# Performance work log

Hardware: AMD Instinct MI355X
Metric: run time of the kernel (lower is better)

The kernel has to match this reference:

```python
import math
import jax, jax.numpy as jnp
from jax import lax
import numpy as np


D_MODEL = 1024
BATCH = 2
SEQ = 8192
DEPTH = 4

GRID_W = 64
CTX_LEN = 256
EPS = 1e-6

DN_H = 4
DN_DK = 128
DN_DV = 128
SHORT_CONV = 3
GLA_H = 4
GLA_DK = 64
GLA_DV = 128
GLA_RANK = 16
GLA_TAU = 16.0
CHUNK = 64
REC_SIZES = (DN_H * DN_DK, DN_H * DN_DK, DN_H * DN_DV, DN_H * DN_DV, 2 * DN_H, 2 * DN_H,
             GLA_H * GLA_DK, GLA_H * GLA_DK, GLA_H * GLA_DV, GLA_H * GLA_DV, 2 * GLA_RANK)
REC_IN = sum(REC_SIZES)
REC_MIX = DN_H * DN_DV + GLA_H * GLA_DV

ATT_H = 8
ATT_KVH = 2
ATT_G = ATT_H // ATT_KVH
ATT_HD = 128
ATT_QKV = (ATT_H + 2 * ATT_KVH) * ATT_HD
Q_BLOCK = 128
ROPE_THETA = 10000.0
ROPE_PAIRS = ATT_HD // 4

D_FF = 2816
FFN_CONV = 3


def _rms(x):
    xf = x.astype(jnp.float32)
    return (xf * lax.rsqrt(jnp.mean(xf * xf, axis=-1, keepdims=True) + EPS)).astype(x.dtype)


def _l2n(x):
    return x * lax.rsqrt(jnp.sum(x * x, axis=-1, keepdims=True) + EPS)


def _modulate(h, shift, scale):
    return h * (1.0 + scale) + shift


def _ada(cond, w, b):
    m = (jax.nn.silu(cond) @ w + b)[:, None, :]
    return jnp.split(m, 6, axis=-1)


def _dwconv(x, w):
    K = w.shape[0]
    p = K // 2
    T = x.shape[1]
    xp = jnp.pad(x, ((0, 0), (p, p), (0, 0)))
    out = xp[:, 0:T] * w[0]
    for i in range(1, K):
        out = out + xp[:, i:i + T] * w[i]
    return out


def _heads(a, n_heads):
    B, T, _ = a.shape
    return jnp.swapaxes(a.reshape(B, T, n_heads, -1), 1, 2)


def _tokens(a):
    B, H, T, hd = a.shape
    return jnp.swapaxes(a, 1, 2).reshape(B, T, H * hd)


def _identity(a):
    return a


def _reverse(a):
    return jnp.flip(a, axis=2)


def _delta_chunked(q, k, v, g, beta, s0):
    B, H, T, _ = q.shape
    dv = v.shape[-1]
    n = T // CHUNK
    q, k, v = (a.reshape(B, H, n, CHUNK, a.shape[-1]) for a in (q, k, v))
    g, beta = (a.reshape(B, H, n, CHUNK) for a in (g, beta))
    G = jnp.cumsum(g, axis=-1)
    incl = jnp.tril(jnp.ones((CHUNK, CHUNK), bool))
    decay = jnp.exp(jnp.where(incl, G[..., :, None] - G[..., None, :], -jnp.inf))
    kb = k * beta[..., None]
    A = jnp.tril(jnp.einsum('bhnid,bhnjd->bhnij', kb, k) * decay, -1)
    eye = jnp.eye(CHUNK, dtype=q.dtype)
    tinv = lax.linalg.triangular_solve(eye + A, jnp.broadcast_to(eye, A.shape),
                                       left_side=True, lower=True, unit_diagonal=True)
    u = tinv @ (v * beta[..., None])
    w = tinv @ (kb * jnp.exp(G)[..., None])
    intra = jnp.einsum('bhnid,bhnjd->bhnij', q, k) * decay
    q_dec = q * jnp.exp(G)[..., None]
    k_dec = k * jnp.exp(G[..., -1:] - G)[..., None]
    g_last = jnp.exp(G[..., -1])

    def step(S, xs):
        qd, kd, w_c, u_c, a_c, gl = xs
        v_new = u_c - w_c @ S
        o = qd @ S + a_c @ v_new
        return S * gl[..., None, None] + jnp.swapaxes(kd, -1, -2) @ v_new, o

    xs = tuple(jnp.moveaxis(a, 2, 0) for a in (q_dec, k_dec, w, u, intra, g_last))
    S, o = lax.scan(step, s0, xs)
    return jnp.moveaxis(o, 0, 2).reshape(B, H, T, dv), S


def _gla_chunked(q, k, v, log_a, s0):
    B, H, T, _ = q.shape
    dv = v.shape[-1]
    n = T // CHUNK
    q, k, v, log_a = (a.reshape(B, H, n, CHUNK, a.shape[-1]) for a in (q, k, v, log_a))
    b = jnp.cumsum(log_a, axis=3)
    b_mid = b[:, :, :, CHUNK // 2:CHUNK // 2 + 1]
    att = jnp.tril(jnp.einsum('bhnid,bhnjd->bhnij', q * jnp.exp(b - b_mid), k * jnp.exp(b_mid - b)))
    o_intra = att @ v
    q_inter = q * jnp.exp(b)
    k_state = k * jnp.exp(b[..., -1:, :] - b)
    a_last = jnp.exp(b[..., -1, :])

    def step(S, xs):
        qd, kd, vc, al = xs
        o = qd @ S
        return S * al[..., :, None] + jnp.swapaxes(kd, -1, -2) @ vc, o

    xs = tuple(jnp.moveaxis(a, 2, 0) for a in (q_inter, k_state, v, a_last))
    S, o_inter = lax.scan(step, s0, xs)
    o = o_intra + jnp.moveaxis(o_inter, 0, 2)
    return o.reshape(B, H, T, dv), S


def _bidir_scan(scan_fn, shared_c, dir_c, shared_l, dir_l, state_shape):
    out_c = 0.0
    out_l = 0.0
    for d in range(2):
        f = _identity if d == 0 else _reverse
        args_c = [f(a) for a in shared_c] + [f(a[d]) for a in dir_c]
        args_l = [f(a) for a in shared_l] + [f(a[d]) for a in dir_l]
        o_c, s_c = scan_fn(*args_c, jnp.zeros(state_shape, jnp.float32))
        o_l, _ = scan_fn(*args_l, s_c)
        out_c = out_c + f(o_c)
        out_l = out_l + f(o_l)
    return out_c, out_l


def _recurrent_mixer(h_c, h_l, w_in, conv_w, a_log, dt_bias, dn_norm, gla_w2, gla_b2, gla_norm, w_out):
    offs = np.cumsum(REC_SIZES)[:-1].tolist()
    f32 = jnp.float32

    def prep(h):
        B, T, _ = h.shape
        dq, dk, dv, dz, da, db, gq, gk, gv, gr, gg = jnp.split(h @ w_in, offs, axis=-1)
        qkv = jax.nn.silu(_dwconv(jnp.concatenate([dq, dk, dv], axis=-1), conv_w)).astype(f32)
        dq, dk, dv = jnp.split(qkv, [DN_H * DN_DK, 2 * DN_H * DN_DK], axis=-1)
        dq = _l2n(_heads(dq, DN_H)) * DN_DK ** -0.5
        dk = _l2n(_heads(dk, DN_H))
        dv = _heads(dv, DN_H)
        g = -jnp.exp(a_log) * jax.nn.softplus(da.astype(f32).reshape(B, T, 2, DN_H) + dt_bias)
        beta = jax.nn.sigmoid(db.astype(f32).reshape(B, T, 2, DN_H))
        g = jnp.transpose(g, (2, 0, 3, 1))
        beta = jnp.transpose(beta, (2, 0, 3, 1))
        gq = _heads(gq.astype(f32), GLA_H) * GLA_DK ** -0.5
        gk = _heads(gk.astype(f32), GLA_H)
        gv = _heads(gv.astype(f32), GLA_H)
        la = jnp.einsum('btdr,drk->dbtk', gg.astype(f32).reshape(B, T, 2, GLA_RANK), gla_w2) + gla_b2[:, None, None, :]
        la = jax.nn.log_sigmoid(la) / GLA_TAU
        la = jnp.transpose(la.reshape(2, B, T, GLA_H, GLA_DK), (0, 1, 3, 2, 4))
        return (dq, dk, dv), (g, beta), (gq, gk, gv), (la,), _heads(dz, DN_H), _heads(gr, GLA_H)

    dn_sc, dn_dc, gla_sc, gla_dc, z_c, r_c = prep(h_c)
    dn_sl, dn_dl, gla_sl, gla_dl, z_l, r_l = prep(h_l)
    B = h_l.shape[0]
    dn_c, dn_l = _bidir_scan(_delta_chunked, dn_sc, dn_dc, dn_sl, dn_dl, (B, DN_H, DN_DK, DN_DV))
    gla_c, gla_l = _bidir_scan(_gla_chunked, gla_sc, gla_dc, gla_sl, gla_dl, (B, GLA_H, GLA_DK, GLA_DV))

    def merge(dn, gla, z, r, dtype):
        dn = _rms(dn) * dn_norm * jax.nn.silu(z)
        gla = _rms(gla) * gla_norm * jax.nn.silu(r)
        return jnp.concatenate([_tokens(dn), _tokens(gla)], axis=-1).astype(dtype) @ w_out

    return merge(dn_c, gla_c, z_c, r_c, h_c.dtype), merge(dn_l, gla_l, z_l, r_l, h_l.dtype)


def _rope_half(x, ang):
    x1, x2 = jnp.split(x.astype(jnp.float32), 2, axis=-1)
    cos = jnp.cos(ang)[:, None, :]
    sin = jnp.sin(ang)[:, None, :]
    return jnp.concatenate([x1 * cos - x2 * sin, x1 * sin + x2 * cos], axis=-1)


def _rope2d(x, ang_row, ang_col):
    xr, xc = jnp.split(x, 2, axis=-1)
    return jnp.concatenate([_rope_half(xr, ang_row), _rope_half(xc, ang_col)], axis=-1).astype(x.dtype)


def _attend(q, k, v):
    s = jnp.einsum('bqkgd,bskd->bkgqs', q.astype(jnp.float32), k.astype(jnp.float32)) * ATT_HD ** -0.5
    p = jax.nn.softmax(s, axis=-1)
    return jnp.einsum('bkgqs,bskd->bqkgd', p.astype(v.dtype), v)


def _attention_mixer(h_c, h_l, w_qkv, q_norm, k_norm, w_out, ang_row, ang_col, need_ctx):
    def prep(h, rotary):
        B, T, _ = h.shape
        q, k, v = jnp.split(h @ w_qkv, [ATT_H * ATT_HD, (ATT_H + ATT_KVH) * ATT_HD], axis=-1)
        q = _rms(q.reshape(B, T, ATT_H, ATT_HD)) * q_norm
        k = _rms(k.reshape(B, T, ATT_KVH, ATT_HD)) * k_norm
        if rotary:
            q = _rope2d(q, ang_row, ang_col)
            k = _rope2d(k, ang_row, ang_col)
        return q.reshape(B, T, ATT_KVH, ATT_G, ATT_HD), k, v.reshape(B, T, ATT_KVH, ATT_HD)

    qc, kc, vc = prep(h_c, False)
    ql, kl, vl = prep(h_l, True)
    keys = jnp.concatenate([kc, kl], axis=1)
    vals = jnp.concatenate([vc, vl], axis=1)
    B, T, _ = h_l.shape
    nb = T // Q_BLOCK
    qb = jnp.moveaxis(ql.reshape(B, nb, Q_BLOCK, ATT_KVH, ATT_G, ATT_HD), 1, 0)
    ol = lax.map(lambda qblk: _attend(qblk, keys, vals), qb)
    ol = jnp.moveaxis(ol, 0, 1).reshape(B, T, ATT_H * ATT_HD) @ w_out
    if need_ctx:
        oc = _attend(qc, kc, vc).reshape(B, h_c.shape[1], ATT_H * ATT_HD) @ w_out
    else:
        oc = None
    return oc, ol


def _conv_ffn(h, w_up, conv_w, w_down):
    gate, val = jnp.split(h @ w_up, 2, axis=-1)
    gate = _dwconv(gate, conv_w)
    return (jax.nn.silu(gate) * val) @ w_down


def setup_inputs(seed: int = 0) -> dict:
    key = jax.random.key(seed)
    ks = iter(jax.random.split(key, 32))
    f32 = jnp.float32

    def nrm(shape, scale):
        return jax.random.normal(next(ks), shape, f32) * scale

    def gain(shape):
        return 1.0 + nrm(shape, 0.02)

    NE = (DEPTH + 1) // 2
    NO = DEPTH // 2
    dt = jnp.exp(jax.random.uniform(next(ks), (NE, 2, DN_H), f32, math.log(1e-3), math.log(1e-1)))
    return {
        'x': nrm((BATCH, SEQ, D_MODEL), 1.0),
        'c': nrm((BATCH, D_MODEL), 1.0),
        'ctx': nrm((BATCH, CTX_LEN, D_MODEL), 1.0),
        'c_ctx': nrm((D_MODEL,), 1.0),
        'mod_w': nrm((DEPTH, D_MODEL, 6 * D_MODEL), 0.5 * D_MODEL ** -0.5),
        'mod_b': nrm((DEPTH, 6 * D_MODEL), 0.02),
        'rec_w_in': nrm((NE, D_MODEL, REC_IN), D_MODEL ** -0.5),
        'rec_conv': nrm((NE, SHORT_CONV, 2 * DN_H * DN_DK + DN_H * DN_DV), 0.5),
        'dn_a_log': jnp.log(jax.random.uniform(next(ks), (NE, 2, DN_H), f32, 1.0, 16.0)),
        'dn_dt_bias': dt + jnp.log(-jnp.expm1(-dt)),
        'dn_norm': gain((NE, DN_DV)),
        'gla_w2': nrm((NE, 2, GLA_RANK, GLA_H * GLA_DK), GLA_RANK ** -0.5),
        'gla_b2': nrm((NE, 2, GLA_H * GLA_DK), 0.1),
        'gla_norm': gain((NE, GLA_DV)),
        'rec_w_out': nrm((NE, REC_MIX, D_MODEL), REC_MIX ** -0.5),
        'att_w_qkv': nrm((NO, D_MODEL, ATT_QKV), D_MODEL ** -0.5),
        'att_q_norm': gain((NO, ATT_HD)),
        'att_k_norm': gain((NO, ATT_HD)),
        'att_w_out': nrm((NO, ATT_H * ATT_HD, D_MODEL), (ATT_H * ATT_HD) ** -0.5),
        'ffn_w_up': nrm((DEPTH, D_MODEL, 2 * D_FF), D_MODEL ** -0.5),
        'ffn_conv': nrm((DEPTH, FFN_CONV, D_FF), 0.5),
        'ffn_w_down': nrm((DEPTH, D_FF, D_MODEL), D_FF ** -0.5),
        'final_norm': gain((D_MODEL,)),
    }


def reference(x, c, ctx, c_ctx, mod_w, mod_b, rec_w_in, rec_conv, dn_a_log, dn_dt_bias, dn_norm,
              gla_w2, gla_b2, gla_norm, rec_w_out, att_w_qkv, att_q_norm, att_k_norm, att_w_out,
              ffn_w_up, ffn_conv, ffn_w_down, final_norm):
# ... rest of the reference not shown
```

## Files before the change

kernel.hip:

```cpp
#include <hip/hip_runtime.h>
#include <hip/hip_cooperative_groups.h>
#include <cstdio>
#include <cstdint>
namespace cg = cooperative_groups;

#ifndef MK_COOP
#define MK_COOP 1
#endif

typedef unsigned short bf16_t;
typedef short bf16x8 __attribute__((ext_vector_type(8)));
typedef short s16x4 __attribute__((ext_vector_type(4)));
typedef float f32x16 __attribute__((ext_vector_type(16)));
typedef float f32x8 __attribute__((ext_vector_type(8)));
typedef float f32x4 __attribute__((ext_vector_type(4)));
typedef unsigned u32x4 __attribute__((ext_vector_type(4)));
#define DI __device__ __forceinline__
#define LBAR() do { asm volatile("s_waitcnt lgkmcnt(0)" ::: "memory"); __builtin_amdgcn_s_barrier(); asm volatile("" ::: "memory"); } while (0)
#define MFMA32(a, b, c) __builtin_amdgcn_mfma_f32_32x32x16_bf16((a), (b), (c), 0, 0, 0)

constexpr int DM = 1024, TB = 8448, CTXL = 256, LAT = 8192, MROWS = 2 * TB;
constexpr int NCH = 132;
constexpr int DFF = 2816;
constexpr int NREC = 3840;
// ... 449 lines not shown
    const int R0 = job * 64;
    for (int tt = 0; tt < 8; ++tt) {
      const int tl = wid * 8 + tt, R = R0 + tl; const int b = R >= TB ? 1 : 0, pp = R - b * TB;
      const bool hasp = !(pp == 0 || pp == CTXL), hasn = !(pp == CTXL - 1 || pp == TB - 1);
#pragma unroll
      for (int part = 0; part < 3; ++part) {
        const int ch = part * 512 + lane * 8;
        const bf16x8 zc = *(const bf16x8*)(P1 + (size_t)R * 1536 + ch);
        bf16x8 zp = {}, zn = {};
        if (hasp) zp = *(const bf16x8*)(P1 + (size_t)(R - 1) * 1536 + ch);
        if (hasn) zn = *(const bf16x8*)(P1 + (size_t)(R + 1) * 1536 + ch);
        float o[8]; float ss = 0.f;
#pragma unroll
        for (int j = 0; j < 8; ++j) { const float a = bf2f((bf16_t)zp[j]) * cw[ch + j] + bf2f((bf16_t)zc[j]) * cw[1536 + ch + j] + bf2f((bf16_t)zn[j]) * cw[3072 + ch + j];
          o[j] = siluf(a); ss += o[j] * o[j]; }
        if (part < 2) {
          ss += __shfl_xor(ss, 1); ss += __shfl_xor(ss, 2); ss += __shfl_xor(ss, 4); ss += __shfl_xor(ss, 8);
          float sc = rsqrtf(ss + EPSF); if (part == 0) sc *= 0.08838834764831845f;
#pragma unroll
          for (int j = 0; j < 8; ++j) o[j] *= sc;
        }
        u32x4 w = {cvtpk(o[0], o[1]), cvtpk(o[2], o[3]), cvtpk(o[4], o[5]), cvtpk(o[6], o[7])};
        bf16_t* dst = part == 0 ? QQ : (part == 1 ? QK : QV);
        *(u32x4*)(dst + (size_t)R * 512 + lane * 8) = w;
        if (part == 1) *(u32x4*)(kl + tl * 512 + lane * 8) = w;
      }
      if (lane < 16) {
        const int q = lane & 7;
        if (lane < 8) { const float da = SM[(size_t)R * 64 + q]; GB[(size_t)R * 16 + q] = -expf(p.dn_a_log[e * 8 + q]) * softplusf(da + p.dn_dt_bias[e * 8 + q]); }
        else { const float db = SM[(size_t)R * 64 + 8 + q]; GB[(size_t)R * 16 + 8 + q] = sigmf(db); }
      }
    }
    __syncthreads();
    {
      const int b = R0 >= TB ? 1 : 0, c = (R0 - b * TB) / 64; const int h = tid >> 7, dk = tid & 127;
      bf16_t* dst = KT + ((((size_t)b * 4 + h) * NCH + c) * 128 + dk) * 64;
#pragma unroll
      for (int g8 = 0; g8 < 8; ++g8) { unsigned w[4];
#pragma unroll
        for (int j = 0; j < 4; ++j) { const unsigned lo = kl[(g8 * 8 + 2 * j) * 512 + tid], hi2 = kl[(g8 * 8 + 2 * j + 1) * 512 + tid]; w[j] = lo | (hi2 << 16); }
        *(u32x4*)(dst + g8 * 8) = (u32x4){w[0], w[1], w[2], w[3]}; }
    }
    __syncthreads();
  }
}

__device__ __forceinline__ void ph_dn_d1(const P& p, char* lds) {
  const int tid = TIDX(), wid = tid >> 6, lane = tid & 63, r32 = lane & 31, hi = lane >> 5;
  const bf16_t* QQ = (const bf16_t*)(p.ws + OFF_D + D_QQ); const bf16_t* QK = (const bf16_t*)(p.ws + OFF_D + D_QK); const bf16_t* QV = (const bf16_t*)(p.ws + OFF_D + D_QV);
  const float* GB = (const float*)(p.ws + OFF_GB);
  bf16_t* W_ = (bf16_t*)(p.ws + OFF_D + D_W); bf16_t* U_ = (bf16_t*)(p.ws + OFF_HBF); bf16_t* INTRA = (bf16_t*)(p.ws + OFF_D + D_INTRA);
  float* SC = (float*)(p.ws + OFF_SC); float* GLS = (float*)(p.ws + OFF_GL);
  float* KK = (float*)lds; float* QKm = KK + 64 * 65; float* Ad = QKm + 64 * 65; float* Gs = Ad + 2 * 4096; float* Bs = Gs + 128;
  for (int job = BIDX(); job < 8 * NCH; job += GDIM()) {
    const int b = job / (4 * NCH), h = (job / NCH) & 3, c = job % NCH;
    const size_t Rb = (size_t)b * TB + (size_t)c * 64;
    {
      const int w4 = wid & 3, mi = w4 & 1, ni = w4 >> 1;
      const bf16_t* As = wid < 4 ? QK : QQ;
      const bf16_t* arow = As + (Rb + 32 * mi + r32) * 512 + h * 128 + hi * 8;
      const bf16_t* brow = QK + (Rb + 32 * ni + r32) * 512 + h * 128 + hi * 8;
      f32x16 acc = {}; acc = mma_rows<8>(arow, brow, acc);
      float* dst = wid < 4 ? KK : QKm;
#pragma unroll
      for (int r = 0; r < 16; ++r) dst[(32 * mi + crow(r, hi)) * 65 + 32 * ni + r32] = acc[r];
    }
    if (tid < 128) { const int d = tid >> 6, ip = tid & 63, t = d ? 63 - ip : ip; Gs[tid] = GB[(Rb + t) * 16 + d * 4 + h]; Bs[tid] = GB[(Rb + t) * 16 + 8 + d * 4 + h]; }
    __syncthreads();
    if (tid == 0 || tid == 64) { float s = 0.f; for (int i = 0; i < 64; ++i) { s += Gs[tid + i]; Gs[tid + i] = s; } }
    __syncthreads();
    const int n0 = c, n1 = c < 4 ? 3 - c : 135 - c;
    const size_t cj0 = ((size_t)(0 * 2 + b) * 4 + h) * NCH + n0, cj1 = ((size_t)(1 * 2 + b) * 4 + h) * NCH + n1;
    for (int e2 = tid; e2 < 8192; e2 += 512) {
      const int d = e2 >> 12, ip = (e2 >> 6) & 63, jp = e2 & 63; const int i = d ? 63 - ip : ip, j = d ? 63 - jp : jp;
      const float dec = jp <= ip ? expf(Gs[d * 64 + ip] - Gs[d * 64 + jp]) : 0.f;
      Ad[d * 4096 + ip * 64 + jp] = jp < ip ? Bs[d * 64 + ip] * KK[i * 65 + j] * dec : 0.f;
      const size_t cj = d ? cj1 : cj0;
      INTRA[(cj * 64 + ip) * 64 + jp] = f2bf(QKm[i * 65 + j] * dec);
    }
    if (tid < 128) { const int d = tid >> 6, ip = tid & 63; const size_t cj = d ? cj1 : cj0; const float gi = Gs[tid], gl = Gs[d * 64 + 63];
      SC[(cj * 64 + ip) * 2] = expf(gi); SC[(cj * 64 + ip) * 2 + 1] = expf(gl - gi); if (ip == 0) GLS[cj] = expf(gl); }
    __syncthreads();
    {
      const int d = tid >> 8, cc = tid & 255; const size_t cj = d ? cj1 : cj0;
      int dofs = d * 64, aofs = d * 4096; asm volatile("" : "+v"(dofs), "+v"(aofs));
      float x[64];
      {
        const bf16_t* srcb = (cc < 128 ? QV + h * 128 + cc : QK + h * 128 + (cc - 128)) + (Rb + (d ? 63 : 0)) * 512;
        const long step = d ? -512 : 512;
#pragma unroll
        for (int g = 0; g < 8; ++g) {
#pragma unroll
          for (int q8 = 0; q8 < 8; ++q8) { const int ip = g * 8 + q8; x[ip] = bf2f(srcb[ip * step]); }
          asm volatile("" ::: "memory");
        }
        if (cc < 128) {
#pragma unroll
          for (int ip = 0; ip < 64; ++ip) x[ip] *= Bs[dofs + ip];
        } else {
#pragma unroll
          for (int ip = 0; ip < 64; ++ip) x[ip] *= Bs[dofs + ip] * expf(Gs[dofs + ip]);
        }
      }
      const float* Arow = Ad + aofs;
#pragma unroll
      for (int ip = 1; ip < 64; ++ip) {
        float s = 0.f;
#pragma unroll
        for (int j4 = 0; j4 < (ip + 3) / 4; ++j4) { const f32x4 a = *(const f32x4*)(Arow + ip * 64 + 4 * j4);
          s += a[0] * x[4 * j4] + a[1] * x[4 * j4 + 1] + a[2] * x[4 * j4 + 2] + a[3] * x[4 * j4 + 3]; }
        x[ip] -= s;
      }
      bf16_t* dst = cc < 128 ? U_ + cj * 64 * 128 + cc : W_ + cj * 64 * 128 + (cc - 128);
#pragma unroll
      for (int ip = 0; ip < 64; ++ip) dst[ip * 128] = f2bf(x[ip]);
    }
    __syncthreads();
  }
}

typedef _Float16 h16x8 __attribute__((ext_vector_type(8)));
__device__ __forceinline__ void ph_gla_b(const P& p, char* lds, int e) {
  const int tid = TIDX(), wid = tid >> 6, lane = tid & 63;
  const float* SM = (const float*)(p.ws + OFF_SM);
  float* w2S = (float*)lds;
  float* b2S = w2S + 8192;
  for (int i = tid; i < 8192; i += 512) { const int d = i >> 12, hh = (i >> 10) & 3, r = (i >> 6) & 15, j = i & 63; w2S[i] = p.gla_w2[(((size_t)e * 2 + d) * 16 + r) * 256 + hh * 64 + j]; }
  if (tid < 512) b2S[tid] = p.gla_b2[(size_t)e * 512 + tid];
  __syncthreads();
  int jb = 8 * wid; asm volatile("" : "+v"(jb));
  for (int job = BIDX(); job < 16 * NCH; job += GDIM()) {
    const int n = job % NCH, sq = job / NCH; const int dir = sq >> 3, b = (sq >> 2) & 1, h = sq & 3;
    const int c = dir == 0 ? n : (n < 4 ? 3 - n : 135 - n);
    const size_t row = (size_t)b * TB + (size_t)c * 64 + (dir ? 63 - lane : lane);
    const float* gp = SM + row * 64 + 16 + dir * 16;
    const f32x4 g0 = *(const f32x4*)(gp), g1 = *(const f32x4*)(gp + 4), g2 = *(const f32x4*)(gp + 8), g3 = *(const f32x4*)(gp + 12);
    const float gg_[16] = {g0[0], g0[1], g0[2], g0[3], g1[0], g1[1], g1[2], g1[3], g2[0], g2[1], g2[2], g2[3], g3[0], g3[1], g3[2], g3[3]};
    const float* wb = w2S + (dir * 4 + h) * 1024 + jb; const float* bb2 = b2S + dir * 256 + h * 64 + jb;
    f32x4 sa = *(const f32x4*)(bb2), sb = *(const f32x4*)(bb2 + 4);
#pragma unroll
    for (int r = 0; r < 16; ++r) { const f32x4 wa = *(const f32x4*)(wb + r * 64), wq = *(const f32x4*)(wb + r * 64 + 4); sa += gg_[r] * wa; sb += gg_[r] * wq; }
    float la[8];
#pragma unroll
    for (int jj = 0; jj < 4; ++jj) { const float x0 = sa[jj], x1 = sb[jj];
      la[jj] = (fminf(x0, 0.f) - log1pf(expf(-fabsf(x0)))) * 0.0625f; la[4 + jj] = (fminf(x1, 0.f) - log1pf(expf(-fabsf(x1)))) * 0.0625f; }
#pragma unroll
    for (int o = 1; o < 64; o <<= 1) {
#pragma unroll
      for (int jj = 0; jj < 8; ++jj) { const float v = __shfl_up(la[jj], o); la[jj] += lane >= o ? v : 0.f; }
    }
    h16x8 hv;
#pragma unroll
    for (int jj = 0; jj < 8; ++jj) hv[jj] = (_Float16)la[jj];
    _Float16* dst = (_Float16*)(p.ws + (dir ? OFF_B16_1 : OFF_WC)) + ((((size_t)b * 4 + h) * NCH + n) * 64 + lane) * 64 + jb;
    *(h16x8*)dst = hv;
  }
}

struct DnSet { bf16x8 fa[8]; };
__device__ __forceinline__ void dn_scan(const P& p, char* lds, int job) {
  const int tid = TIDX(), wid = tid >> 6, lane = tid & 63, r32 = lane & 31, hi = lane >> 5;
  const int dir = job >> 5, b = (job >> 4) & 1, h = (job >> 2) & 3, n0 = (job & 3) * 32;
  const bf16_t* QQ = (const bf16_t*)(p.ws + OFF_D + D_QQ); const bf16_t* KT = (const bf16_t*)(p.ws + OFF_D + D_KT);
  const bf16_t* W_ = (const bf16_t*)(p.ws + OFF_D + D_W); const bf16_t* U_ = (const bf16_t*)(p.ws + OFF_HBF); const bf16_t* INTRA = (const bf16_t*)(p.ws + OFF_D + D_INTRA);
  const float* SC = (const float*)(p.ws + OFF_SC); const float* GLS = (const float*)(p.ws + OFF_GL);
  bf16_t* DNO = (bf16_t*)(p.ws + OFF_D + D_DNO);
  bf16_t* ST = (bf16_t*)lds; bf16_t* vTa = ST + 32 * 136; bf16_t* vTb = vTa + 32 * 72;
  float* scS = (float*)(vTb + 32 * 72);
  bf16_t* uS = (bf16_t*)(scS + 256);
  bf16_t* inS = uS + 2 * 64 * 40;
  for (int i = tid; i < 32 * 136; i += 512) ST[i] = 0;
  f32x16 accS = {};
  const size_t seq = ((size_t)dir * 2 + b) * 4 + h;
  const int mi = wid & 1, di = wid - 4;
  const int role = wid < 2 ? 0 : (wid < 4 ? 1 : 2);
  const int tt = tid - 256;
  DnSet fs[3]; float gls[3] = {0.f, 0.f, 0.f};
  u32x4 stU[2], stI0[2]; float stS[2] = {0.f, 0.f};
#define DN_CH(n_) const int n__ = (n_); const int c__ = dir == 0 ? n__ : (n__ < 4 ? 3 - n__ : 135 - n__); const size_t Rb__ = (size_t)b * TB + (size_t)c__ * 64; const size_t cj__ = seq * NCH + n__;
#define DN_LOAD(S, GL, n_) do { DN_CH(n_) \
    const int ipl__ = 32 * mi + r32, tl__ = dir ? 63 - ipl__ : ipl__; \
    const bf16_t* b0__ = W_ + cj__ * 8192 + (32 * mi + r32) * 128 + hi * 8; \
    const bf16_t* b1__ = QQ + (Rb__ + tl__) * 512 + h * 128 + hi * 8; \
    const bf16_t* b2__ = KT + ((((size_t)b * 4 + h) * NCH + c__) * 128 + 32 * (wid & 3) + r32) * 64 + hi * 8; \
    const bf16_t* bs__ = role == 0 ? b0__ : (role == 1 ? b1__ : b2__); \
    _Pragma("unroll") for (int ks = 0; ks < 8; ++ks) S.fa[ks] = *(const bf16x8*)(bs__ + ks * 16); \
    GL = GLS[cj__]; } while (0)
#define DN_STAGE_LD(q_, n_) do { DN_CH(n_) (void)Rb__; \
      stU[q_] = *(const u32x4*)(U_ + cj__ * 8192 + ((tid & 255) >> 2) * 128 + n0 + (tid & 3) * 8); \
      stI0[q_] = *(const u32x4*)(INTRA + cj__ * 4096 + (tid >> 3) * 64 + (tid & 7) * 8); \
      stS[q_] = SC[cj__ * 128 + (tid & 127)]; } while (0)
#define DN_STAGE_ST(q_, bf_) do { *(u32x4*)(inS + (bf_) * 4608 + (tid >> 3) * 72 + (tid & 7) * 8) = stI0[q_]; \
      if (tid < 256) *(u32x4*)(uS + (bf_) * 2560 + (tid >> 2) * 40 + (tid & 3) * 8) = stU[q_]; \
      if (tid < 128) scS[(bf_) * 128 + tid] = stS[q_]; } while (0)
#define DN_STEP(S, GL, n_, bf_) do { DN_CH(n_) (void)cj__; \
    const float* sc__ = scS + (bf_) * 128; \
    if (role < 2) { _Pragma("unroll") for (int r = 0; r < 16; ++r) accS[r] = 0.f; } \
    if (role < 2) { const bf16_t* sb__ = ST + r32 * 136 + hi * 8; \
      _Pragma("unroll") for (int ks = 0; ks < 8; ++ks) accS = MFMA32(S.fa[ks], *(const bf16x8*)(sb__ + ks * 16), accS); \
      if (role == 0) { const bf16_t* us__ = uS + (bf_) * 2560 + r32; \
        _Pragma("unroll") for (int r = 0; r < 16; ++r) { const int ip = 32 * mi + crow(r, hi); const float vn = bf2f(us__[ip * 40]) - accS[r]; \
          vTa[r32 * 72 + ip] = f2bf(vn); const int to = dir ? 63 - ip : ip; vTb[r32 * 72 + to] = f2bf(vn * sc__[ip * 2 + 1]); } } \
      else { _Pragma("unroll") for (int r = 0; r < 16; ++r) accS[r] *= sc__[(32 * mi + crow(r, hi)) * 2]; } } \
    LBAR(); \
    if (role == 1) { const bf16_t* vb__ = vTa + r32 * 72 + hi * 8; const bf16_t* ib__ = inS + (bf_) * 4608 + (32 * mi + r32) * 72 + hi * 8; \
      _Pragma("unroll") for (int ks = 0; ks < 4; ++ks) accS = MFMA32(*(const bf16x8*)(ib__ + ks * 16), *(const bf16x8*)(vb__ + ks * 16), accS); \
      _Pragma("unroll") for (int r = 0; r < 16; ++r) { const int ip = 32 * mi + crow(r, hi), t = dir ? 63 - ip : ip; \
        DNO[((size_t)dir * MROWS + Rb__ + t) * 512 + h * 128 + n0 + r32] = f2bf(accS[r]); } } \
    else if (role == 2) { const bf16_t* vb__ = vTb + r32 * 72 + hi * 8; \
      _Pragma("unroll") for (int r = 0; r < 16; ++r) accS[r] *= GL; \
      _Pragma("unroll") for (int ks = 0; ks < 4; ++ks) accS = MFMA32(S.fa[ks], *(const bf16x8*)(vb__ + ks * 16), accS); \
      _Pragma("unroll") for (int r = 0; r < 16; ++r) ST[r32 * 136 + 32 * di + crow(r, hi)] = f2bf(accS[r]); } \
    LBAR(); } while (0)
  DN_STAGE_LD(0, 0); DN_STAGE_ST(0, 0); DN_STAGE_LD(1, 1);
  DN_LOAD(fs[0], gls[0], 0); DN_LOAD(fs[1], gls[1], 1);
  __syncthreads();
  for (int nb6 = 0; nb6 < NCH; nb6 += 6) {
#pragma unroll
    for (int k = 0; k < 6; ++k) {
      const int n = nb6 + k; const int n2 = n + 2 < NCH ? n + 2 : NCH - 1;
      DN_STAGE_ST((k + 1) & 1, (k + 1) & 1);
      DN_LOAD(fs[(k + 2) % 3], gls[(k + 2) % 3], n2); DN_STAGE_LD(k & 1, n2);
      DN_STEP(fs[k % 3], gls[k % 3], n, k & 1);
    }
  }
#undef DN_CH
#undef DN_LOAD
#undef DN_STAGE_LD
#undef DN_STAGE_ST
#undef DN_STEP
}

DI float fast_logsig(float s) { return fminf(s, 0.f) - __logf(1.f + __expf(-fabsf(s))); }
struct GlaRegs { h16x8 ba, bb; bf16x8 qa, qb, ka, kb, v8; };
__device__ __forceinline__ void gla_scan(const P& p, char* lds, int job, int e) {
  const int tid = TIDX(), wid = tid >> 6, lane = tid & 63, r32 = lane & 31, hi = lane >> 5;
  const int dir = job >> 5, b = (job >> 4) & 1, h = (job >> 2) & 3, n0 = (job & 3) * 32;
  const bf16_t* P2 = (const bf16_t*)(p.ws + OFF_D + D_P2); const float* SM = (const float*)(p.ws + OFF_SM);
  bf16_t* GLAO = (bf16_t*)(p.ws + OFF_D + D_GLAO);
  const _Float16* B16 = (const _Float16*)(p.ws + (dir ? OFF_B16_1 : OFF_WC));
  float* w2S = (float*)lds; float* b2S = w2S + 1024; float* aLb = b2S + 64;
  bf16_t* ops = (bf16_t*)(aLb + 128);
  constexpr int OPB = (4 * 64 + 32) * 72;
  bf16_t* attp = ops + 2 * OPB;
  bf16_t* STb = attp + 2 * 32 * 72;
  for (int i = tid; i < 2 * 32 * 72; i += 512) STb[i] = 0;
  f32x16 accS = {};
  __syncthreads();
  GlaRegs RG[3];
  int jb0 = 16 * (wid & 3); asm volatile("" : "+v"(jb0));
  int vtb0 = 8 * (wid & 3) * 72 + lane; asm volatile("" : "+v"(vtb0));
#define GLA_LOAD(R, n_) do { const int n__ = (n_) < NCH ? (n_) : NCH - 1; const int c__ = dir == 0 ? n__ : (n__ < 4 ? 3 - n__ : 135 - n__); const size_t row__ = (size_t)b * TB + (size_t)c__ * 64 + (dir ? 63 - lane : lane); \
    const _Float16* bp__ = B16 + ((((size_t)b * 4 + h) * NCH + n__) * 64 + lane) * 64 + 16 * (wid & 3); R.ba = *(const h16x8*)(bp__); R.bb = *(const h16x8*)(bp__ + 8); \
    const bf16_t* pr__ = P2 + row__ * 2048; R.qa = *(const bf16x8*)(pr__ + 512 + h * 64 + 16 * (wid & 3)); R.qb = *(const bf16x8*)(pr__ + 512 + h * 64 + 16 * (wid & 3) + 8); \
    R.ka = *(const bf16x8*)(pr__ + 768 + h * 64 + 16 * (wid & 3)); R.kb = *(const bf16x8*)(pr__ + 768 + h * 64 + 16 * (wid & 3) + 8); R.v8 = *(const bf16x8*)(pr__ + 1024 + h * 128 + n0 + 8 * (wid & 3)); } while (0)
#define GLA_HALF(R, BV, QV, KV, jb) do { \
    float eqe[8], eke[8], eqi[8]; \
    _Pragma("unroll") for (int jj = 0; jj < 8; ++jj) { const int j = (jb) + jj; const float bb = (float)BV[jj]; const float bm = __int_as_float(__builtin_amdgcn_readlane(__float_as_int(bb), 32)), bl = __int_as_float(__builtin_amdgcn_readlane(__float_as_int(bb), 63)); \
      const float q_ = bf2f((bf16_t)QV[jj]) * 0.125f, k_ = bf2f((bf16_t)KV[jj]); \
      eqe[jj] = q_ * __expf(bb - bm); eke[jj] = k_ * __expf(bm - bb); eqi[jj] = q_ * __expf(bb); ksT_[j * 72 + lane] = f2bf(k_ * __expf(bl - bb)); if (lane == 63) aL_[j] = __expf(bl); } \
    *(u32x4*)(qe_ + lane * 72 + (jb)) = (u32x4){cvtpk(eqe[0], eqe[1]), cvtpk(eqe[2], eqe[3]), cvtpk(eqe[4], eqe[5]), cvtpk(eqe[6], eqe[7])}; \
    *(u32x4*)(ke_ + lane * 72 + (jb)) = (u32x4){cvtpk(eke[0], eke[1]), cvtpk(eke[2], eke[3]), cvtpk(eke[4], eke[5]), cvtpk(eke[6], eke[7])}; \
    *(u32x4*)(qi_ + lane * 72 + (jb)) = (u32x4){cvtpk(eqi[0], eqi[1]), cvtpk(eqi[2], eqi[3]), cvtpk(eqi[4], eqi[5]), cvtpk(eqi[6], eqi[7])}; } while (0)
#define GLA_PREP(R, bf_) do { bf16_t* qe_ = ops + (bf_) * OPB; bf16_t* ke_ = qe_ + 64 * 72; bf16_t* qi_ = ke_ + 64 * 72; bf16_t* ksT_ = qi_ + 64 * 72; bf16_t* vT_ = ksT_ + 64 * 72; float* aL_ = aLb + (bf_) * 64; \
    GLA_HALF(R, R.ba, R.qa, R.ka, jb0); GLA_HALF(R, R.bb, R.qb, R.kb, jb0 + 8); \
    _Pragma("unroll") for (int q_ = 0; q_ < 8; ++q_) vT_[vtb0 + q_ * 72] = (bf16_t)R.v8[q_]; } while (0)
#define GLA_MMA(n_, bf_) do { const int nq__ = (n_); const int bf = (bf_); \
      const bf16_t* qe_ = ops + bf * OPB; const bf16_t* ke_ = qe_ + 64 * 72; const bf16_t* qi_ = ke_ + 64 * 72; const bf16_t* ksT_ = qi_ + 64 * 72; const bf16_t* vT_ = ksT_ + 64 * 72; const float* aL_ = aLb + bf * 64; \
      const bf16_t* STr = STb + bf * 32 * 72; bf16_t* STw = STb + (bf ^ 1) * 32 * 72; \
      if (wid < 6) { \
        const int mi = wid - 4; bf16_t* attw = attp + mi * 32 * 72; \
        const int c = dir == 0 ? nq__ : (nq__ < 4 ? 3 - nq__ : 135 - nq__); const size_t Rb = (size_t)b * TB + (size_t)c * 64; \
        f32x16 acc = {}; acc = mma_rows<4>(qi_ + (32 * mi + r32) * 72 + hi * 8, STr + r32 * 72 + hi * 8, acc); \
        { f32x16 a0 = {}; a0 = mma_rows<4>(qe_ + (32 * mi + r32) * 72 + hi * 8, ke_ + r32 * 72 + hi * 8, a0); \
          _Pragma("unroll") for (int r = 0; r < 16; ++r) { const int ipl = crow(r, hi); attw[ipl * 72 + r32] = f2bf((mi == 1 || r32 <= ipl) ? a0[r] : 0.f); } \
          f32x16 a1 = {}; if (mi == 1) a1 = mma_rows<4>(qe_ + (32 + r32) * 72 + hi * 8, ke_ + (32 + r32) * 72 + hi * 8, a1); \
          _Pragma("unroll") for (int r = 0; r < 16; ++r) { const int ipl = crow(r, hi); attw[ipl * 72 + 32 + r32] = f2bf((mi == 1 && r32 <= ipl) ? a1[r] : 0.f); } } \
        asm volatile("s_waitcnt lgkmcnt(0)" ::: "memory"); \
        acc = mma_rows<4>(attw + r32 * 72 + hi * 8, vT_ + r32 * 72 + hi * 8, acc); \
        _Pragma("unroll") for (int r = 0; r < 16; ++r) { const int ip = 32 * mi + crow(r, hi), t = dir ? 63 - ip : ip; \
          GLAO[((size_t)dir * MROWS + Rb + t) * 512 + h * 128 + n0 + r32] = f2bf(acc[r]); } \
      } else { \
        const int di = wid - 6; \
        _Pragma("unroll") for (int r = 0; r < 16; ++r) accS[r] *= aL_[32 * di + crow(r, hi)]; \
        accS = mma_rows<4>(ksT_ + (32 * di + r32) * 72 + hi * 8, vT_ + r32 * 72 + hi * 8, accS); \
        _Pragma("unroll") for (int r = 0; r < 16; ++r) STw[r32 * 72 + 32 * di + crow(r, hi)] = f2bf(accS[r]); \
      } } while (0)
  GLA_LOAD(RG[0], 0);
  if (wid < 4) { GLA_PREP(RG[0], 0); }
  GLA_LOAD(RG[1], 1); GLA_LOAD(RG[2], 2); GLA_LOAD(RG[0], 3);
  LBAR();
  for (int nb6 = 0; nb6 < NCH; nb6 += 6) {
#pragma unroll
    for (int k = 0; k < 6; ++k) {
      const int n = nb6 + k;
      if (wid < 4) { if (n + 1 < NCH) { GLA_PREP(RG[(k + 1) % 3], (k + 1) & 1); } } else { GLA_MMA(n, k & 1); }
      GLA_LOAD(RG[(k + 1) % 3], n + 4);
      LBAR();
    }
  }
#undef GLA_MMA
#undef GLA_LOAD
#undef GLA_HALF
#undef GLA_PREP
}

__device__ __forceinline__ void ph_merge(const P& p, int e) {
  const int tid = TIDX(), wid = tid >> 6, lane = tid & 63, l16 = lane & 15, sub = lane >> 4;
  const bf16_t* DNO = (const bf16_t*)(p.ws + OFF_D + D_DNO); const bf16_t* GLAO = (const bf16_t*)(p.ws + OFF_D + D_GLAO);
  const bf16_t* P2 = (const bf16_t*)(p.ws + OFF_D + D_P2); bf16_t* hb = (bf16_t*)(p.ws + OFF_HBF);
  f32x8 nwd = *(const f32x8*)(p.dn_norm + e * 128 + l16 * 8), nwg = *(const f32x8*)(p.gla_norm + e * 128 + l16 * 8);
  for (int R4 = (BIDX() * 8 + wid) * 4; R4 < MROWS; R4 += GDIM() * 32) {
    const size_t R = R4 + sub;
    bf16x8 a[8], bq[8], zz[8];
#pragma unroll
    for (int g = 0; g < 8; ++g) { const bf16_t* src = g < 4 ? DNO : GLAO; const int hc = (g & 3) * 128 + l16 * 8;
      a[g] = *(const bf16x8*)(src + R * 512 + hc); bq[g] = *(const bf16x8*)(src + ((size_t)MROWS + R) * 512 + hc);
      zz[g] = *(const bf16x8*)(P2 + R * 2048 + (g < 4 ? 0 : 1536) + hc); }
#pragma unroll
    for (int g = 0; g < 8; ++g) {
      float v[8]; float ss = 0.f;
#pragma unroll
      for (int j = 0; j < 8; ++j) { v[j] = bf2f((bf16_t)a[g][j]) + bf2f((bf16_t)bq[g][j]); ss += v[j] * v[j]; }
      ss += __shfl_xor(ss, 1); ss += __shfl_xor(ss, 2); ss += __shfl_xor(ss, 4); ss += __shfl_xor(ss, 8);
      const float rs = rsqrtf(ss * (1.f / 128.f) + EPSF);
      float o[8];
#pragma unroll
      for (int j = 0; j < 8; ++j) o[j] = v[j] * rs * (g < 4 ? nwd[j] : nwg[j]) * siluf(bf2f((bf16_t)zz[g][j]));
      *(u32x4*)(hb + R * 1024 + g * 128 + l16 * 8) = (u32x4){cvtpk(o[0], o[1]), cvtpk(o[2], o[3]), cvtpk(o[4], o[5]), cvtpk(o[6], o[7])};
    }
  }
}

DI float silu_fast(float x) { return x / (1.f + __expf(-x)); }
__device__ __forceinline__ void ph_ffnact(const P& p, int L) {
  bf16_t* U = (bf16_t*)(p.ws + OFF_D);
  const float* cw = p.ffn_conv + (size_t)L * 3 * DFF;
  const size_t items = (size_t)MROWS * 352, stride = (size_t)GDIM() * 512;
  for (size_t it0 = (size_t)BIDX() * 512 + TIDX(); it0 < items; it0 += 2 * stride) {
    bf16x8 zc[2], zp[2], zn[2], vv[2]; int Rr[2], cc[2]; bool ok[2];
#pragma unroll
    for (int q = 0; q < 2; ++q) {
      size_t it = it0 + q * stride; ok[q] = it < items; if (!ok[q]) it = it0;
      const int R = (int)(it / 352), c0 = (int)(it % 352) * 8; const int b = R >= TB ? 1 : 0, pp = R - b * TB;
      const bool hasp = !(pp == 0 || pp == CTXL), hasn = !(pp == CTXL - 1 || pp == TB - 1);
      Rr[q] = R; cc[q] = c0;
      zc[q] = *(const bf16x8*)(U + (size_t)R * 5632 + c0);
      zp[q] = *(const bf16x8*)(U + (size_t)(hasp ? R - 1 : R) * 5632 + c0);
      zn[q] = *(const bf16x8*)(U + (size_t)(hasn ? R + 1 : R) * 5632 + c0);
      vv[q] = *(const bf16x8*)(U + (size_t)R * 5632 + DFF + c0);
      if (!hasp) zp[q] = (bf16x8){0, 0, 0, 0, 0, 0, 0, 0};
      if (!hasn) zn[q] = (bf16x8){0, 0, 0, 0, 0, 0, 0, 0};
    }
#pragma unroll
    for (int q = 0; q < 2; ++q) {
      const int c0 = cc[q];
      const f32x8 w0 = *(const f32x8*)(cw + c0), w1 = *(const f32x8*)(cw + DFF + c0), w2 = *(const f32x8*)(cw + 2 * DFF + c0);
// ... 149 lines not shown
  float rli[16];
#pragma unroll
  for (int r = 0; r < 16; ++r) rli[r] = __builtin_amdgcn_rcpf(li_l[crow(r, hi)]);
  bf16_t* Ow = Ob + (long)(wid * QBLK) * LDO;
#pragma unroll
  for (int r = 0; r < 16; ++r) { int orow = crow(r, hi);
    for (int d0 = 0; d0 < 4; ++d0) Ow[(long)orow * LDO + d0 * 32 + r32] = f2bf(o[d0][r] * rli[r]); }
#undef SLOAD
#undef SWRITE
#undef SWAIT
#undef RESC
}
}

__device__ __forceinline__ void ph_attn(const P& p, char* lds, bool need_ctx) {
  const bf16_t* QKV = (const bf16_t*)(p.ws + OFF_D); bf16_t* hb = (bf16_t*)(p.ws + OFF_HBF);
  const int nunits = need_ctx ? 528 : 512;
  for (int u = BIDX(); u < nunits; u += GDIM()) {
    int b, h, seq; size_t qrow;
    if (u < 512) { b = u >> 8; const int rem = u & 255; h = rem >> 5; qrow = (size_t)b * TB + CTXL + (size_t)(rem & 31) * 256; seq = TB; }
    else { const int uu = u - 512; b = uu >> 3; h = uu & 7; qrow = (size_t)b * TB; seq = CTXL; }
    const int kvh = h >> 2;
    const bf16_t* Kh = QKV + (size_t)b * TB * 1536 + 1024 + kvh * 128;
    const bf16_t* Vh = QKV + (size_t)b * TB * 1536 + 1280 + kvh * 128;
    at::attn_dense_body(QKV + qrow * 1536 + h * 128, Kh, Vh, hb + qrow * 1024 + h * 128, seq, lds);
    __syncthreads();
  }
}

__device__ __forceinline__ void ph_final(const P& p) {
  const int tid = TIDX(), wid = tid >> 6, lane = tid & 63;
  const float* xr = (const float*)(p.ws + OFF_XRES);
  for (int q = BIDX() * 8 + wid; q < 2 * LAT; q += GDIM() * 8) {
    const int b = q >> 13, t = q & (LAT - 1); const float* row = xr + ((size_t)b * TB + CTXL + t) * 1024;
    f32x4 v[4]; float ss = 0.f;
#pragma unroll
    for (int i = 0; i < 4; ++i) { v[i] = *(const f32x4*)(row + i * 256 + lane * 4); ss += v[i][0] * v[i][0] + v[i][1] * v[i][1] + v[i][2] * v[i][2] + v[i][3] * v[i][3]; }
    ss = wave_sum(ss); const float rs = rsqrtf(ss * (1.f / 1024.f) + EPSF);
#pragma unroll
    for (int i = 0; i < 4; ++i) { const int c0 = i * 256 + lane * 4; const f32x4 g = *(const f32x4*)(p.final_norm + c0); f32x4 o = v[i] * rs * g; *(f32x4*)(p.out + (size_t)q * 1024 + c0) = o; }
  }
}

constexpr int NPHASES = 42;
#ifndef ONLY_PH
#define ONLY_PH -1
#endif
#define EN(x) (ONLY_PH < 0 || ONLY_PH == (x))
#ifndef PROBE_REP
#define PROBE_REP -1
#endif
#define RUN(cls, ...) do { if (EN(cls)) { for (int rep_ = 0; rep_ < ((PROBE_REP == (cls)) ? 2 : 1); ++rep_) { if (rep_) xcd_barrier(*xbp); __VA_ARGS__; } } } while (0)
__device__ __forceinline__ void run_phase(const P& p0, int ph, char* lds, const XcdBarrier* xbp) {
  P p = p0; asm volatile("" : "+s"(p.ws));
  if (ph == NPHASES - 1) { if (EN(11)) ph_final(p); return; }
  const int q = ph - 1; int L, sub;
  if (q < 11) { L = 0; sub = q; } else if (q < 20) { L = 1; sub = q - 11; } else if (q < 31) { L = 2; sub = q - 20; } else { L = 3; sub = q - 31; }
  const bool even = (L & 1) == 0; const int e = L >> 1;
  bf16_t* W1 = (bf16_t*)(p.ws + OFF_WC); bf16_t* W2 = (bf16_t*)(p.ws + OFF_WC + WC_W2);
  bf16_t* hb = (bf16_t*)(p.ws + OFF_HBF); float* xr = (float*)(p.ws + OFF_XRES);
  const float* mods = (const float*)(p.ws + OFF_MODS) + (size_t)L * 3 * 6144;
  bf16_t* W3 = (bf16_t*)(p.ws + OFF_W3);
#define CVT_MIX(LL, skipb) do { const int L_ = (LL); if ((L_ & 1) == 0) { cvt_weight(p.rec_w_in + (size_t)(L_ >> 1) * 1024 * 3632, W1, 1024, 3632, NREC, true, skipb); cvt_weight(p.rec_w_out + (size_t)(L_ >> 1) * 1024 * 1024, W3, 1024, 1024, 1024, false, skipb); } \
    else { cvt_weight(p.att_w_qkv + (size_t)(L_ >> 1) * 1024 * 1536, W1, 1024, 1536, 1536, false, skipb); cvt_weight(p.att_w_out + (size_t)(L_ >> 1) * 1024 * 1024, W3, 1024, 1024, 1024, false, skipb); } } while (0)
#define CVT_FFN(LL, skipb) do { const int L_ = (LL); cvt_weight(p.ffn_w_up + (size_t)L_ * 1024 * 5632, W1, 1024, 5632, 5632, false, skipb); cvt_weight(p.ffn_w_down + (size_t)L_ * DFF * 1024, W2, DFF, 1024, 1024, false, skipb); } while (0)
  if (ph == 0) { RUN(0, ph_init(p, lds); CVT_MIX(0, 0)); return; }
  int fs = even ? sub - 7 : sub - 5;
  if (fs >= 0) {
    if (fs == 0) { RUN(1, ph_norm(p, L, 1)); }
    else if (fs == 1) { RUN(2, gemm8(lds, hb, 1024, W1, 1024, 5632, L == 3, EpiBf8{(bf16_t*)(p.ws + OFF_D), 5632})); }
    else if (fs == 2) { if (EN(8)) ph_ffnact(p, L); }
    else { if (EN(2)) { gemm8(lds, (const bf16_t*)(p.ws + OFF_D) + DFF, 5632, W2, DFF, 1024, L == 3, EpiRes8{xr, mods + 5 * 1024}); if (L < 3) CVT_MIX(L + 1, 8); } }
    return;
  }
  if (even) {
    switch (sub) {
      case 0: RUN(1, ph_norm(p, L, 0)); break;
      case 1: RUN(2, gemm8(lds, hb, 1024, W1, 1024, NREC, false, EpiRec8{(bf16_t*)(p.ws + OFF_D + D_P1), (bf16_t*)(p.ws + OFF_D + D_P2), (float*)(p.ws + OFF_SM)})); break;
      case 2: RUN(3, ph_dnprep(p, lds, e)); break;
      case 3: RUN(4, ph_dn_d1(p, lds); ph_gla_b(p, lds, e)); break;
      case 4: RUN(5, if (BIDX() < 64) { dn_scan(p, lds, BIDX()); } else if (BIDX() < 128) { gla_scan(p, lds, BIDX() - 64, e); });
        if (PROBE_REP == 55) { xcd_barrier(*xbp); if (BIDX() < 64) { dn_scan(p, lds, BIDX()); } }
        if (PROBE_REP == 56) { xcd_barrier(*xbp); if (BIDX() >= 64 && BIDX() < 128) { gla_scan(p, lds, BIDX() - 64, e); } }
        break;
      case 5: RUN(7, ph_merge(p, e)); break;
      case 6: if (EN(2)) { gemm8(lds, hb, 1024, W3, 1024, 1024, false, EpiRes8{xr, mods + 2 * 1024}); CVT_FFN(L, 8); } break;
    }
  } else {
    const int o = L >> 1;
    switch (sub) {
      case 0: RUN(1, ph_norm(p, L, 0)); break;
      case 1: RUN(2, gemm8(lds, hb, 1024, W1, 1024, 1536, false, EpiBf8{(bf16_t*)(p.ws + OFF_D), 1536})); break;
      case 2: if (EN(9)) ph_qknorm(p, lds, o); break;
      case 3: RUN(10, ph_attn(p, lds, L != 3)); break;
      case 4: if (EN(2)) { gemm8(lds, hb, 1024, W3, 1024, 1024, L == 3, EpiRes8{xr, mods + 2 * 1024}); CVT_FFN(L, L == 3 ? 0 : 8); } break;
    }
  }
}

template <bool COOP>
__global__ void __launch_bounds__(512, 1) mk_kernel(P p, int ph0, int ph1) {
  extern __shared__ __attribute__((aligned(16))) char smem[];
  if constexpr (COOP) {
    if (ph0 < 0) cg::this_grid().sync();
    volatile LAS unsigned* st = (volatile LAS unsigned*)(smem + LDS_BYTES);
    if (threadIdx.x < 4) st[threadIdx.x] = 0u;
    __syncthreads();
// ... 39 lines not shown
```

Before: 5.769 ms.

## Stage V/K in LDS, wave-scan cumsum, fast exp, role-templated scans, deeper prefetch

In the DeltaNet chunk-prep phase, the 64x128 V and K tiles are staged into LDS with vector loads instead of strided scalar global reads. The serial per-thread cumsum is replaced by a shuffle prefix scan, which also removes one barrier, and expf is swapped for __expf. The DN and GLA scan kernels are templated on wave role so branches resolve at compile time, and the DN scan stage prefetch depth goes from 2 to 3. The workspace pointer opacity trick is also reworked. The changes cost extra LDS and registers and use lower-precision exponentials.

Result: faster. 5.637 ms (-2.3%).

```diff
diff --git a/kernel.hip b/kernel.hip
--- a/kernel.hip
+++ b/kernel.hip
@@ -525,9 +525,17 @@
   bf16_t* W_ = (bf16_t*)(p.ws + OFF_D + D_W); bf16_t* U_ = (bf16_t*)(p.ws + OFF_HBF); bf16_t* INTRA = (bf16_t*)(p.ws + OFF_D + D_INTRA);
   float* SC = (float*)(p.ws + OFF_SC); float* GLS = (float*)(p.ws + OFF_GL);
   float* KK = (float*)lds; float* QKm = KK + 64 * 65; float* Ad = QKm + 64 * 65; float* Gs = Ad + 2 * 4096; float* Bs = Gs + 128;
+  bf16_t* Vs = (bf16_t*)(Bs + 128); bf16_t* Ks = Vs + 64 * 128;
   for (int job = BIDX(); job < 8 * NCH; job += GDIM()) {
     const int b = job / (4 * NCH), h = (job / NCH) & 3, c = job % NCH;
     const size_t Rb = (size_t)b * TB + (size_t)c * 64;
+    {
+      const int srow = tid >> 4, spc = (tid & 15) * 8;
+      const u32x4 v0 = *(const u32x4*)(QV + (Rb + srow) * 512 + h * 128 + spc), v1 = *(const u32x4*)(QV + (Rb + 32 + srow) * 512 + h * 128 + spc);
+      const u32x4 k0 = *(const u32x4*)(QK + (Rb + srow) * 512 + h * 128 + spc), k1 = *(const u32x4*)(QK + (Rb + 32 + srow) * 512 + h * 128 + spc);
+      *(u32x4*)(Vs + srow * 128 + spc) = v0; *(u32x4*)(Vs + (32 + srow) * 128 + spc) = v1;
+      *(u32x4*)(Ks + srow * 128 + spc) = k0; *(u32x4*)(Ks + (32 + srow) * 128 + spc) = k1;
+    }
     {
       const int w4 = wid & 3, mi = w4 & 1, ni = w4 >> 1;
       const bf16_t* As = wid < 4 ? QK : QQ;
@@ -538,41 +546,39 @@
 #pragma unroll
       for (int r = 0; r < 16; ++r) dst[(32 * mi + crow(r, hi)) * 65 + 32 * ni + r32] = acc[r];
     }
-    if (tid < 128) { const int d = tid >> 6, ip = tid & 63, t = d ? 63 - ip : ip; Gs[tid] = GB[(Rb + t) * 16 + d * 4 + h]; Bs[tid] = GB[(Rb + t) * 16 + 8 + d * 4 + h]; }
-    __syncthreads();
-    if (tid == 0 || tid == 64) { float s = 0.f; for (int i = 0; i < 64; ++i) { s += Gs[tid + i]; Gs[tid + i] = s; } }
+    if (tid < 128) { const int d = tid >> 6, ip = tid & 63, t = d ? 63 - ip : ip; float g = GB[(Rb + t) * 16 + d * 4 + h]; Bs[tid] = GB[(Rb + t) * 16 + 8 + d * 4 + h];
+#pragma unroll
+      for (int o = 1; o < 64; o <<= 1) { const float v = __shfl_up(g, o); g += ip >= o ? v : 0.f; }
+      Gs[tid] = g; }
     __syncthreads();
     const int n0 = c, n1 = c < 4 ? 3 - c : 135 - c;
     const size_t cj0 = ((size_t)(0 * 2 + b) * 4 + h) * NCH + n0, cj1 = ((size_t)(1 * 2 + b) * 4 + h) * NCH + n1;
     for (int e2 = tid; e2 < 8192; e2 += 512) {
       const int d = e2 >> 12, ip = (e2 >> 6) & 63, jp = e2 & 63; const int i = d ? 63 - ip : ip, j = d ? 63 - jp : jp;
-      const float dec = jp <= ip ? expf(Gs[d * 64 + ip] - Gs[d * 64 + jp]) : 0.f;
+      const float dec = jp <= ip ? __expf(Gs[d * 64 + ip] - Gs[d * 64 + jp]) : 0.f;
       Ad[d * 4096 + ip * 64 + jp] = jp < ip ? Bs[d * 64 + ip] * KK[i * 65 + j] * dec : 0.f;
       const size_t cj = d ? cj1 : cj0;
       INTRA[(cj * 64 + ip) * 64 + jp] = f2bf(QKm[i * 65 + j] * dec);
     }
     if (tid < 128) { const int d = tid >> 6, ip = tid & 63; const size_t cj = d ? cj1 : cj0; const float gi = Gs[tid], gl = Gs[d * 64 + 63];
-      SC[(cj * 64 + ip) * 2] = expf(gi); SC[(cj * 64 + ip) * 2 + 1] = expf(gl - gi); if (ip == 0) GLS[cj] = expf(gl); }
+      SC[(cj * 64 + ip) * 2] = __expf(gi); SC[(cj * 64 + ip) * 2 + 1] = __expf(gl - gi); if (ip == 0) GLS[cj] = __expf(gl); }
     __syncthreads();
     {
       const int d = tid >> 8, cc = tid & 255; const size_t cj = d ? cj1 : cj0;
       int dofs = d * 64, aofs = d * 4096; asm volatile("" : "+v"(dofs), "+v"(aofs));
       float x[64];
       {
-        const bf16_t* srcb = (cc < 128 ? QV + h * 128 + cc : QK + h * 128 + (cc - 128)) + (Rb + (d ? 63 : 0)) * 512;
-        const long step = d ? -512 : 512;
-#pragma unroll
-        for (int g = 0; g < 8; ++g) {
-#pragma unroll
-          for (int q8 = 0; q8 < 8; ++q8) { const int ip = g * 8 + q8; x[ip] = bf2f(srcb[ip * step]); }
-          asm volatile("" ::: "memory");
-        }
+        int vofs = cc < 128 ? cc : 64 * 128 + (cc - 128); asm volatile("" : "+v"(vofs));
+#pragma unroll
+        for (int ip = 0; ip < 64; ++ip) x[ip] = bf2f(Vs[vofs + ip * 128]);
+#pragma unroll
+        for (int ip = 0; ip < 32; ++ip) { const float a_ = x[ip], b_ = x[63 - ip]; x[ip] = d ? b_ : a_; x[63 - ip] = d ? a_ : b_; }
         if (cc < 128) {
 #pragma unroll
           for (int ip = 0; ip < 64; ++ip) x[ip] *= Bs[dofs + ip];
         } else {
 #pragma unroll
-          for (int ip = 0; ip < 64; ++ip) x[ip] *= Bs[dofs + ip] * expf(Gs[dofs + ip]);
+          for (int ip = 0; ip < 64; ++ip) x[ip] *= Bs[dofs + ip] * __expf(Gs[dofs + ip]);
         }
       }
       const float* Arow = Ad + aofs;
@@ -631,7 +637,8 @@
 }
 
 struct DnSet { bf16x8 fa[8]; };
-__device__ __forceinline__ void dn_scan(const P& p, char* lds, int job) {
+template <int ROLE>
+__device__ __forceinline__ void dn_scan_t(const P& p, char* lds, int job) {
   const int tid = TIDX(), wid = tid >> 6, lane = tid & 63, r32 = lane & 31, hi = lane >> 5;
   const int dir = job >> 5, b = (job >> 4) & 1, h = (job >> 2) & 3, n0 = (job & 3) * 32;
   const bf16_t* QQ = (const bf16_t*)(p.ws + OFF_D + D_QQ); const bf16_t* KT = (const bf16_t*)(p.ws + OFF_D + D_KT);
@@ -646,10 +653,10 @@
   f32x16 accS = {};
   const size_t seq = ((size_t)dir * 2 + b) * 4 + h;
   const int mi = wid & 1, di = wid - 4;
-  const int role = wid < 2 ? 0 : (wid < 4 ? 1 : 2);
+  constexpr int role = ROLE;
   const int tt = tid - 256;
   DnSet fs[3]; float gls[3] = {0.f, 0.f, 0.f};
-  u32x4 stU[2], stI0[2]; float stS[2] = {0.f, 0.f};
+  u32x4 stU[3], stI0[3]; float stS[3] = {0.f, 0.f, 0.f};
 #define DN_CH(n_) const int n__ = (n_); const int c__ = dir == 0 ? n__ : (n__ < 4 ? 3 - n__ : 135 - n__); const size_t Rb__ = (size_t)b * TB + (size_t)c__ * 64; const size_t cj__ = seq * NCH + n__;
 #define DN_LOAD(S, GL, n_) do { DN_CH(n_) \
     const int ipl__ = 32 * mi + r32, tl__ = dir ? 63 - ipl__ : ipl__; \
@@ -664,8 +671,8 @@
       stI0[q_] = *(const u32x4*)(INTRA + cj__ * 4096 + (tid >> 3) * 64 + (tid & 7) * 8); \
       stS[q_] = SC[cj__ * 128 + (tid & 127)]; } while (0)
 #define DN_STAGE_ST(q_, bf_) do { *(u32x4*)(inS + (bf_) * 4608 + (tid >> 3) * 72 + (tid & 7) * 8) = stI0[q_]; \
-      if (tid < 256) *(u32x4*)(uS + (bf_) * 2560 + (tid >> 2) * 40 + (tid & 3) * 8) = stU[q_]; \
-      if (tid < 128) scS[(bf_) * 128 + tid] = stS[q_]; } while (0)
+      if (ROLE < 2) *(u32x4*)(uS + (bf_) * 2560 + (tid >> 2) * 40 + (tid & 3) * 8) = stU[q_]; \
+      if (ROLE == 0) scS[(bf_) * 128 + tid] = stS[q_]; } while (0)
 #define DN_STEP(S, GL, n_, bf_) do { DN_CH(n_) (void)cj__; \
     const float* sc__ = scS + (bf_) * 128; \
     if (role < 2) { _Pragma("unroll") for (int r = 0; r < 16; ++r) accS[r] = 0.f; } \
@@ -685,15 +692,16 @@
       _Pragma("unroll") for (int ks = 0; ks < 4; ++ks) accS = MFMA32(S.fa[ks], *(const bf16x8*)(vb__ + ks * 16), accS); \
       _Pragma("unroll") for (int r = 0; r < 16; ++r) ST[r32 * 136 + 32 * di + crow(r, hi)] = f2bf(accS[r]); } \
     LBAR(); } while (0)
-  DN_STAGE_LD(0, 0); DN_STAGE_ST(0, 0); DN_STAGE_LD(1, 1);
+  DN_STAGE_LD(0, 0); DN_STAGE_ST(0, 0); DN_STAGE_LD(1, 1); DN_STAGE_LD(2, 2);
   DN_LOAD(fs[0], gls[0], 0); DN_LOAD(fs[1], gls[1], 1);
   __syncthreads();
   for (int nb6 = 0; nb6 < NCH; nb6 += 6) {
 #pragma unroll
     for (int k = 0; k < 6; ++k) {
-      const int n = nb6 + k; const int n2 = n + 2 < NCH ? n + 2 : NCH - 1;
-      DN_STAGE_ST((k + 1) & 1, (k + 1) & 1);
-      DN_LOAD(fs[(k + 2) % 3], gls[(k + 2) % 3], n2); DN_STAGE_LD(k & 1, n2);
+      const int n = nb6 + k; const int n2 = n + 2 < NCH ? n + 2 : NCH - 1; const int n3 = n + 3 < NCH ? n + 3 : NCH - 1;
+      DN_STAGE_ST((k + 1) % 3, (k + 1) & 1);
+      DN_STAGE_LD(k % 3, n3);
+      DN_LOAD(fs[(k + 2) % 3], gls[(k + 2) % 3], n2);
       DN_STEP(fs[k % 3], gls[k % 3], n, k & 1);
     }
   }
@@ -704,9 +712,15 @@
 #undef DN_STEP
 }
 
+__device__ __forceinline__ void dn_scan(const P& p, char* lds, int job) {
+  const int wid = TIDX() >> 6;
+  if (wid < 2) dn_scan_t<0>(p, lds, job); else if (wid < 4) dn_scan_t<1>(p, lds, job); else dn_scan_t<2>(p, lds, job);
+}
+
 DI float fast_logsig(float s) { return fminf(s, 0.f) - __logf(1.f + __expf(-fabsf(s))); }
 struct GlaRegs { h16x8 ba, bb; bf16x8 qa, qb, ka, kb, v8; };
-__device__ __forceinline__ void gla_scan(const P& p, char* lds, int job, int e) {
+template <int ROLE>
+__device__ __forceinline__ void gla_scan_t(const P& p, char* lds, int job, int e) {
   const int tid = TIDX(), wid = tid >> 6, lane = tid & 63, r32 = lane & 31, hi = lane >> 5;
   const int dir = job >> 5, b = (job >> 4) & 1, h = (job >> 2) & 3, n0 = (job & 3) * 32;
   const bf16_t* P2 = (const bf16_t*)(p.ws + OFF_D + D_P2); const float* SM = (const float*)(p.ws + OFF_SM);
@@ -741,7 +755,7 @@
 #define GLA_MMA(n_, bf_) do { const int nq__ = (n_); const int bf = (bf_); \
       const bf16_t* qe_ = ops + bf * OPB; const bf16_t* ke_ = qe_ + 64 * 72; const bf16_t* qi_ = ke_ + 64 * 72; const bf16_t* ksT_ = qi_ + 64 * 72; const bf16_t* vT_ = ksT_ + 64 * 72; const float* aL_ = aLb + bf * 64; \
       const bf16_t* STr = STb + bf * 32 * 72; bf16_t* STw = STb + (bf ^ 1) * 32 * 72; \
-      if (wid < 6) { \
+      if (ROLE == 1) { \
         const int mi = wid - 4; bf16_t* attw = attp + mi * 32 * 72; \
         const int c = dir == 0 ? nq__ : (nq__ < 4 ? 3 - nq__ : 135 - nq__); const size_t Rb = (size_t)b * TB + (size_t)c * 64; \
         f32x16 acc = {}; acc = mma_rows<4>(qi_ + (32 * mi + r32) * 72 + hi * 8, STr + r32 * 72 + hi * 8, acc); \
@@ -760,14 +774,14 @@
         _Pragma("unroll") for (int r = 0; r < 16; ++r) STw[r32 * 72 + 32 * di + crow(r, hi)] = f2bf(accS[r]); \
       } } while (0)
   GLA_LOAD(RG[0], 0);
-  if (wid < 4) { GLA_PREP(RG[0], 0); }
+  if (ROLE == 0) { GLA_PREP(RG[0], 0); }
   GLA_LOAD(RG[1], 1); GLA_LOAD(RG[2], 2); GLA_LOAD(RG[0], 3);
   LBAR();
   for (int nb6 = 0; nb6 < NCH; nb6 += 6) {
 #pragma unroll
     for (int k = 0; k < 6; ++k) {
       const int n = nb6 + k;
-      if (wid < 4) { if (n + 1 < NCH) { GLA_PREP(RG[(k + 1) % 3], (k + 1) & 1); } } else { GLA_MMA(n, k & 1); }
+      if (ROLE == 0) { if (n + 1 < NCH) { GLA_PREP(RG[(k + 1) % 3], (k + 1) & 1); } } else { GLA_MMA(n, k & 1); }
       GLA_LOAD(RG[(k + 1) % 3], n + 4);
       LBAR();
     }
@@ -776,6 +790,11 @@
 #undef GLA_LOAD
 #undef GLA_HALF
 #undef GLA_PREP
+}
+
+__device__ __forceinline__ void gla_scan(const P& p, char* lds, int job, int e) {
+  const int wid = TIDX() >> 6;
+  if (wid < 4) gla_scan_t<0>(p, lds, job, e); else if (wid < 6) gla_scan_t<1>(p, lds, job, e); else gla_scan_t<2>(p, lds, job, e);
 }
 
 __device__ __forceinline__ void ph_merge(const P& p, int e) {
@@ -1031,7 +1050,7 @@
 #endif
 #define RUN(cls, ...) do { if (EN(cls)) { for (int rep_ = 0; rep_ < ((PROBE_REP == (cls)) ? 2 : 1); ++rep_) { if (rep_) xcd_barrier(*xbp); __VA_ARGS__; } } } while (0)
 __device__ __forceinline__ void run_phase(const P& p0, int ph, char* lds, const XcdBarrier* xbp) {
-  P p = p0; asm volatile("" : "+s"(p.ws));
+  P p = p0; { size_t zoff = 0; asm volatile("" : "+s"(zoff)); p.ws = p0.ws + zoff; }
   if (ph == NPHASES - 1) { if (EN(11)) ph_final(p); return; }
   const int q = ph - 1; int L, sub;
   if (q < 11) { L = 0; sub = q; } else if (q < 20) { L = 1; sub = q - 11; } else if (q < 31) { L = 2; sub = q - 20; } else { L = 3; sub = q - 31; }
```
